# Kernel optimization log

Measured on AMD Instinct MI355X. Metric: run time of the kernel, lower is better.

Reference implementation:

```python
"""Hybrid bidirectional encoder trunk: interleaved S5 / RG-LRU token mixers, PEER product-key expert channel mixer,
DeepNorm post-LayerNorm, Gemma-3n style gated per-layer input embeddings.

Inputs:
  x_prompt (BATCH, SEQ, D_MODEL), x_sample (DEC_BATCH, DEC_SEQ, D_MODEL)
  p_prompt (DEPTH, BATCH, SEQ, PLE_DIM), p_sample (DEPTH, DEC_BATCH, DEC_SEQ, PLE_DIM)
  shared weights (see setup_inputs)
Outputs: (y_prompt (BATCH, SEQ, D_MODEL), y_sample (DEC_BATCH, DEC_SEQ, D_MODEL))
"""
import math
import jax, jax.numpy as jnp
from jax import lax

D_MODEL = 1024
BATCH = 8
SEQ = 4096
DEPTH = 2
DEC_BATCH = 16
DEC_SEQ = 2048

PLE_DIM = 256
N_MIXERS = 2
N_S5_LAYERS = (DEPTH + 1) // 2
N_RG_LAYERS = DEPTH // 2
S5_WIDTH = D_MODEL
S5_GROUP = 16
S5_GROUPS = S5_WIDTH // S5_GROUP
S5_STATE = 64
S5_DT_MIN = 1e-3
S5_DT_MAX = 1e-1
RG_WIDTH = D_MODEL
RG_BLOCKS = 4
RG_BLOCK = RG_WIDTH // RG_BLOCKS
RG_CONV = 4
RG_CONV_LEFT = 1
RG_C = 8.0
PEER_HEADS = 8
PEER_NKEYS = 128
PEER_EXPERTS = PEER_NKEYS * PEER_NKEYS
PEER_QDIM = 256
PEER_HALF = PEER_QDIM // 2
PEER_TOPK = 16
PEER_CHUNK = 512
ALPHA = (2 * DEPTH) ** 0.25
BETA = (8 * DEPTH) ** -0.25
LN_EPS = 1e-5


F32 = jnp.float32


def _layernorm(x, g, b):
    xf = x.astype(F32)
    mu = jnp.mean(xf, axis=-1, keepdims=True)
    var = jnp.mean(jnp.square(xf - mu), axis=-1, keepdims=True)
    return ((xf - mu) * lax.rsqrt(var + LN_EPS) * g.astype(F32) + b.astype(F32)).astype(x.dtype)


def _cplx_combine(left, right):
    a1r, a1i, b1r, b1i = left
    a2r, a2i, b2r, b2i = right
    return (a1r * a2r - a1i * a2i,
            a1r * a2i + a1i * a2r,
            a2r * b1r - a2i * b1i + b2r,
            a2r * b1i + a2i * b1r + b2i)


def _real_combine(left, right):
    a1, b1 = left
    a2, b2 = right
    return (a1 * a2, a2 * b1 + b2)


def _s5_direction(ug, lam_re, lam_im, log_step, b_re, b_im, c_re, c_im, reverse):
    L = ug.shape[1]
    step = jnp.exp(log_step.astype(F32))[:, None]
    lr = lam_re.astype(F32)
    li = lam_im.astype(F32)
    mag = jnp.exp(lr * step)
    ang = li * step
    ar = mag * jnp.cos(ang)
    ai = mag * jnp.sin(ang)
    den = lr * lr + li * li
    zr = ar - 1.0
    qr = (zr * lr + ai * li) / den
    qi = (ai * lr - zr * li) / den
    br = b_re.astype(F32)
    bi = b_im.astype(F32)
    bbr = qr[..., None] * br - qi[..., None] * bi
    bbi = qr[..., None] * bi + qi[..., None] * br
    bu_r = jnp.einsum('blgc,gpc->blgp', ug, bbr)
    bu_i = jnp.einsum('blgc,gpc->blgp', ug, bbi)
    a_r = jnp.broadcast_to(ar, (1, L) + ar.shape)
    a_i = jnp.broadcast_to(ai, (1, L) + ai.shape)
    _, _, h_r, h_i = lax.associative_scan(_cplx_combine, (a_r, a_i, bu_r, bu_i), reverse=reverse, axis=1)
    return (jnp.einsum('blgp,gcp->blgc', h_r, c_re.astype(F32))
            - jnp.einsum('blgp,gcp->blgc', h_i, c_im.astype(F32)))


def _s5_mixer(x, w_in, lam_re, lam_im, log_step, b_re, b_im, c_re, c_im, d_skip, w_glu):
    bsz, L, _ = x.shape
    u = (x @ w_in).astype(F32)
    ug = u.reshape(bsz, L, S5_GROUPS, S5_GROUP)
    y = (_s5_direction(ug, lam_re[0], lam_im[0], log_step[0], b_re[0], b_im[0], c_re[0], c_im[0], False)
         + _s5_direction(ug, lam_re[1], lam_im[1], log_step[1], b_re[1], b_im[1], c_re[1], c_im[1], True))
    y = y.reshape(bsz, L, S5_WIDTH) + d_skip.astype(F32) * u
    h = jax.nn.gelu(y).astype(x.dtype)
    val, gate = jnp.split(h @ w_glu, 2, axis=-1)
    return val * jax.nn.sigmoid(gate)


def _rg_direction(cf, cb, w_a, b_a, w_x, b_x, lam, reverse):
    shape = cf.shape
    r_gate = jax.nn.sigmoid(jnp.einsum('blhi,hij->blhj', cb, w_a.astype(F32)).reshape(shape) + b_a.astype(F32))
    i_gate = jax.nn.sigmoid(jnp.einsum('blhi,hij->blhj', cb, w_x.astype(F32)).reshape(shape) + b_x.astype(F32))
    log_a = -RG_C * r_gate * jax.nn.softplus(-lam.astype(F32))
    a = jnp.exp(log_a)
    b = jnp.sqrt(-jnp.expm1(2.0 * log_a)) * (i_gate * cf)
    _, h = lax.associative_scan(_real_combine, (a, b), reverse=reverse, axis=1)
    return h


def _rg_mixer(x, w_in, conv_w, conv_b, w_ga, b_ga, w_gx, b_gx, lam, w_out):
    bsz, L, _ = x.shape
    g, r = jnp.split(x @ w_in, 2, axis=-1)
    rp = jnp.pad(r, ((0, 0), (RG_CONV_LEFT, RG_CONV - 1 - RG_CONV_LEFT), (0, 0)))
    c = conv_b + sum(rp[:, k:k + L] * conv_w[k] for k in range(RG_CONV))
    cf = c.astype(F32)
    cb = cf.reshape(bsz, L, RG_BLOCKS, RG_BLOCK)
    h = (_rg_direction(cf, cb, w_ga[0], b_ga[0], w_gx[0], b_gx[0], lam[0], False)
         + _rg_direction(cf, cb, w_ga[1], b_ga[1], w_gx[1], b_gx[1], lam[1], True))
    y = h.astype(x.dtype) * jax.nn.gelu(g)
    return y @ w_out


def _peer(x, w_q, subkeys, u_tab, v_tab):
    bsz, L, D = x.shape
    T = bsz * L
    xt = x.reshape(T, D)
    q = (xt @ w_q).astype(F32).reshape(T, PEER_HEADS, 2, PEER_HALF)
    s = jnp.einsum('thcd,cnd->thcn', q, subkeys.astype(F32))
    sv, si = lax.top_k(s, PEER_TOPK)
    cand_s = (sv[:, :, 0, :, None] + sv[:, :, 1, None, :]).reshape(T, PEER_HEADS, PEER_TOPK * PEER_TOPK)
    cand_e = (si[:, :, 0, :, None] * PEER_NKEYS + si[:, :, 1, None, :]).reshape(T, PEER_HEADS, PEER_TOPK * PEER_TOPK)
    top_s, top_p = lax.top_k(cand_s, PEER_TOPK)
    experts = jnp.take_along_axis(cand_e, top_p, axis=-1).reshape(T, PEER_HEADS * PEER_TOPK)
    gates = jax.nn.softmax(top_s, axis=-1).reshape(T, PEER_HEADS * PEER_TOPK)
    chunk = math.gcd(T, PEER_CHUNK)
    n_blocks = T // chunk

    def expert_block(args):
        xc, ec, gc = args
        act = jax.nn.gelu(jnp.einsum('ckd,cd->ck', u_tab[ec], xc).astype(F32))
        return jnp.einsum('ck,ckd->cd', (gc * act).astype(xc.dtype), v_tab[ec])

    out = lax.map(expert_block, (xt.reshape(n_blocks, chunk, D),
                                 experts.reshape(n_blocks, chunk, PEER_HEADS * PEER_TOPK),
                                 gates.reshape(n_blocks, chunk, PEER_HEADS * PEER_TOPK)))
    return out.reshape(bsz, L, D)


def _trunk(x, p, s5, rg, ln, peer, ple):
    ln1_g, ln1_b, ln2_g, ln2_b = ln
    peer_w_q, peer_subkeys, peer_u, peer_v = peer
    ple_w_proj, ple_w_gate = ple
    for i in range(DEPTH):
        j = i // N_MIXERS
        if i % N_MIXERS == 0:
            mix = _s5_mixer(x, *(w[j] for w in s5))
        else:
            mix = _rg_mixer(x, *(w[j] for w in rg))
        x = _layernorm(ALPHA * x + mix, ln1_g[i], ln1_b[i])
        x = _layernorm(ALPHA * x + _peer(x, peer_w_q[i], peer_subkeys[i], peer_u[i], peer_v[i]), ln2_g[i], ln2_b[i])
        x = x + (p[i] @ ple_w_proj[i]) * jax.nn.sigmoid(x @ ple_w_gate[i])
    return x


def setup_inputs(seed: int = 0) -> dict:
    key = jax.random.key(seed)
    ks = jax.random.split(key, 40)

    def nrm(k, shape, scale):
        return jax.random.normal(k, shape, F32) * scale

    NA, NB, D = N_S5_LAYERS, N_RG_LAYERS, D_MODEL
    G, P, GC = S5_GROUPS, S5_STATE, S5_GROUP
    lam_im_base = math.pi * jnp.arange(P, dtype=F32)
    u_rg = jax.random.uniform(ks[10], (NB, 2, RG_WIDTH), F32, 0.9, 0.999)
    a_rg = u_rg ** (1.0 / RG_C)
    inputs = {
        'x_prompt': nrm(ks[0], (BATCH, SEQ, D), 1.0),
        'x_sample': nrm(ks[1], (DEC_BATCH, DEC_SEQ, D), 1.0),
        'p_prompt': nrm(ks[2], (DEPTH, BATCH, SEQ, PLE_DIM), 1.0),
        'p_sample': nrm(ks[3], (DEPTH, DEC_BATCH, DEC_SEQ, PLE_DIM), 1.0),
        's5_w_in': nrm(ks[4], (NA, D, S5_WIDTH), D ** -0.5),
        's5_lam_re': -0.5 + nrm(ks[5], (NA, 2, G, P), 0.01),
        's5_lam_im': lam_im_base + nrm(ks[6], (NA, 2, G, P), 0.01),
        's5_log_step': jax.random.uniform(ks[7], (NA, 2, G), F32, math.log(S5_DT_MIN), math.log(S5_DT_MAX)),
        's5_b_re': nrm(ks[8], (NA, 2, G, P, GC), (2 * GC) ** -0.5),
        's5_b_im': nrm(ks[9], (NA, 2, G, P, GC), (2 * GC) ** -0.5),
        's5_c_re': nrm(ks[11], (NA, 2, G, GC, P), (2 * P) ** -0.5),
        's5_c_im': nrm(ks[12], (NA, 2, G, GC, P), (2 * P) ** -0.5),
        's5_d': nrm(ks[13], (NA, S5_WIDTH), 1.0),
        's5_w_glu': jnp.concatenate([nrm(ks[14], (NA, S5_WIDTH, D), BETA * S5_WIDTH ** -0.5),
                                     nrm(ks[15], (NA, S5_WIDTH, D), S5_WIDTH ** -0.5)], axis=-1),
        'rg_w_in': nrm(ks[16], (NB, D, 2 * RG_WIDTH), D ** -0.5),
        'rg_conv_w': nrm(ks[17], (NB, RG_CONV, RG_WIDTH), RG_CONV ** -0.5),
        'rg_conv_b': nrm(ks[18], (NB, RG_WIDTH), 0.01),
        'rg_w_gate_a': nrm(ks[19], (NB, 2, RG_BLOCKS, RG_BLOCK, RG_BLOCK), RG_BLOCK ** -0.5),
        'rg_b_gate_a': nrm(ks[20], (NB, 2, RG_WIDTH), 0.01),
        'rg_w_gate_x': nrm(ks[21], (NB, 2, RG_BLOCKS, RG_BLOCK, RG_BLOCK), RG_BLOCK ** -0.5),
        'rg_b_gate_x': nrm(ks[22], (NB, 2, RG_WIDTH), 0.01),
        'rg_lambda': jnp.log(a_rg) - jnp.log1p(-a_rg),
        'rg_w_out': nrm(ks[23], (NB, RG_WIDTH, D), BETA * RG_WIDTH ** -0.5),
        'ln1_g': 1.0 + nrm(ks[24], (DEPTH, D), 0.01),
        'ln1_b': nrm(ks[25], (DEPTH, D), 0.01),
        'ln2_g': 1.0 + nrm(ks[26], (DEPTH, D), 0.01),
        'ln2_b': nrm(ks[27], (DEPTH, D), 0.01),
        'peer_w_q': nrm(ks[28], (DEPTH, D, PEER_HEADS * PEER_QDIM), D ** -0.5),
        'peer_subkeys': nrm(ks[29], (DEPTH, 2, PEER_NKEYS, PEER_HALF), PEER_HALF ** -0.5),
        'peer_u': nrm(ks[30], (DEPTH, PEER_EXPERTS, D), D ** -0.5),
        'peer_v': nrm(ks[31], (DEPTH, PEER_EXPERTS, D), BETA * PEER_HEADS ** -0.5),
        'ple_w_proj': nrm(ks[32], (DEPTH, PLE_DIM, D), PLE_DIM ** -0.5),
        'ple_w_gate': nrm(ks[33], (DEPTH, D, D), D ** -0.5),
    }
    return inputs


def reference(x_prompt, x_sample, p_prompt, p_sample,
              s5_w_in, s5_lam_re, s5_lam_im, s5_log_step, s5_b_re, s5_b_im, s5_c_re, s5_c_im, s5_d, s5_w_glu,
              rg_w_in, rg_conv_w, rg_conv_b, rg_w_gate_a, rg_b_gate_a, rg_w_gate_x, rg_b_gate_x, rg_lambda, rg_w_out,
              ln1_g, ln1_b, ln2_g, ln2_b,
              peer_w_q, peer_subkeys, peer_u, peer_v,
              ple_w_proj, ple_w_gate):
    s5 = (s5_w_in, s5_lam_re, s5_lam_im, s5_log_step, s5_b_re, s5_b_im, s5_c_re, s5_c_im, s5_d, s5_w_glu)
    rg = (rg_w_in, rg_conv_w, rg_conv_b, rg_w_gate_a, rg_b_gate_a, rg_w_gate_x, rg_b_gate_x, rg_lambda, rg_w_out)
    ln = (ln1_g, ln1_b, ln2_g, ln2_b)
    peer = (peer_w_q, peer_subkeys, peer_u, peer_v)
    ple = (ple_w_proj, ple_w_gate)
    y_prompt = _trunk(x_prompt, p_prompt, s5, rg, ln, peer, ple)
    y_sample = _trunk(x_sample, p_sample, s5, rg, ln, peer, ple)
    return (y_prompt, y_sample)
```

## Files before the change

kernel.hip:

```cpp
#include <hip/hip_runtime.h>
#include <hip/hip_cooperative_groups.h>
#include <cstdio>
namespace cg = cooperative_groups;

#ifndef COOP
#define COOP 1
#endif

typedef unsigned short u16;
typedef unsigned int u32;
using bf16x8 = __attribute__((ext_vector_type(8))) short;
using f32x4 = __attribute__((ext_vector_type(4))) float;
typedef float f2 __attribute__((ext_vector_type(2)));
typedef float v32f __attribute__((ext_vector_type(32)));
typedef float v16f __attribute__((ext_vector_type(16)));
typedef unsigned v6u __attribute__((ext_vector_type(6)));

#define DEVI __device__ __forceinline__

constexpr int TS = 32768;
constexpr float ALPHA = 1.41421356237309515f;
constexpr float LN_EPS = 1e-5f;
constexpr size_t MBy = 1ull << 20;

constexpr size_t OFF_WS5IN = 0;
constexpr size_t OFF_WGLU = 2 * MBy;
constexpr size_t OFF_WRGIN = 6 * MBy;
constexpr size_t OFF_WGATES = 10 * MBy;
constexpr size_t OFF_WRGOUT = 12 * MBy;
constexpr size_t OFF_WQ = 14 * MBy;
constexpr size_t OFF_SK = 22 * MBy;
constexpr size_t OFF_WPROJ = 23 * MBy;
constexpr size_t OFF_WPG = 24 * MBy;
constexpr size_t OFF_UB = 28 * MBy;
constexpr size_t OFF_VB = 60 * MBy;
constexpr size_t OFF_UB8 = OFF_UB;
constexpr size_t OFF_VB8 = OFF_UB + 16 * MBy;
constexpr size_t OFF_SCL = OFF_UB + 32 * MBy;
constexpr size_t OFF_ACT = 92 * MBy;
constexpr size_t OFF_XB = OFF_ACT;
constexpr size_t OFF_KEYS = OFF_ACT + 64 * MBy;
constexpr size_t OFF_IDX = OFF_ACT + 96 * MBy;
constexpr size_t OFF_GATE = OFF_ACT + 112 * MBy;
constexpr size_t OFF_SU = OFF_ACT + 128 * MBy;
constexpr size_t OFF_PB = OFF_ACT + 144 * MBy;
constexpr size_t OFF_XB2 = OFF_ACT + 192 * MBy;
constexpr size_t OFF_XIN = OFF_ACT + 256 * MBy;
constexpr size_t OFF_AP = OFF_ACT;
constexpr size_t OFF_HLOC = OFF_ACT + 104 * MBy;
constexpr size_t OFF_HB = OFF_ACT + 192 * MBy;
constexpr size_t OFF_GG = OFF_ACT;
constexpr size_t OFF_R = OFF_ACT + 64 * MBy;
constexpr size_t OFF_C = OFF_ACT + 128 * MBy;
constexpr size_t OFF_AB = OFF_ACT + 192 * MBy;
constexpr size_t OFF_AGG = OFF_ACT + 448 * MBy;
constexpr size_t OFF_CAR = OFF_ACT + 464 * MBy;
constexpr size_t OFF_BT1 = OFF_ACT + 472 * MBy;
constexpr size_t OFF_WST = OFF_BT1 + 48 * MBy;
constexpr size_t OFF_KTAB = OFF_WST + 16 * MBy;
constexpr size_t OFF_POW = OFF_KTAB + 4 * MBy;
constexpr size_t OFF_BBAR = OFF_POW + 3 * MBy;
// ... 78 lines not shown
    __syncthreads();
    if (kt + 64 < K) {
#pragma unroll
      for (int i = 0; i < 4; ++i) { ra[i] = al.load(prow + i * 32, kt + 64 + pk); rb[i] = bl.load(prow + i * 32, kt + 64 + pk); }
    }
#pragma unroll
    for (int ks = 0; ks < 2; ++ks) {
      bf16x8 af[4], bfr[4];
#pragma unroll
      for (int i = 0; i < 4; ++i) af[i] = *reinterpret_cast<const bf16x8*>(As + (wm * 64 + i * 16 + lr) * 72 + ks * 32 + lq * 8);
#pragma unroll
      for (int j = 0; j < 4; ++j) bfr[j] = *reinterpret_cast<const bf16x8*>(Bs + (wn * 64 + j * 16 + lr) * 72 + ks * 32 + lq * 8);
#pragma unroll
      for (int i = 0; i < 4; ++i)
#pragma unroll
        for (int j = 0; j < 4; ++j) acc[i][j] = __builtin_amdgcn_mfma_f32_16x16x32_bf16(af[i], bfr[j], acc[i][j], 0, 0, 0);
    }
  }
  __syncthreads();
  ep(acc);
}

typedef __attribute__((address_space(3))) unsigned lds_u32;
template <class EP>
DEVI void gemm_tile_dma(const u16* A, const int lda, const u16* Bt, const int ldb, const int K, unsigned char* smem, EP ep) {
  const int tid = threadIdx.x, lane = tid & 63, wave = tid >> 6, wm = wave >> 1, wn = wave & 1;
  const int lr = lane & 15, lq = lane >> 4;
  f32x4 acc[4][4];
#pragma unroll
  for (int i = 0; i < 4; ++i)
#pragma unroll
    for (int j = 0; j < 4; ++j) acc[i][j] = f32x4{0.f, 0.f, 0.f, 0.f};
  const int rr = lane >> 3, qq = (lane & 7) ^ rr;
  const u16* ag = A + (size_t)(wave * 32 + rr) * lda + qq * 8;
  const u16* bg = Bt + (size_t)(wave * 32 + rr) * ldb + qq * 8;
  unsigned char* wbase = smem + wave * 4096;
#define GT_ISSUE(stage, kt)                                                                                              \
  do {                                                                                                                   \
    _Pragma("unroll") for (int j = 0; j < 4; ++j) {                                                                      \
      __builtin_amdgcn_global_load_lds((const unsigned*)(ag + (size_t)j * 8 * lda + (kt)),                               \
                                       (lds_u32*)(wbase + (stage) * 32768 + j * 1024), 16, 0, 0);                        \
      __builtin_amdgcn_global_load_lds((const unsigned*)(bg + (size_t)j * 8 * ldb + (kt)),                               \
                                       (lds_u32*)(wbase + (stage) * 32768 + 16384 + j * 1024), 16, 0, 0);                \
    }                                                                                                                    \
  } while (0)
  __syncthreads();
  GT_ISSUE(0, 0);
  const int sw = lr & 7;
  int it = 0;
  for (int kt = 0; kt < K; kt += 64, ++it) {
    asm volatile("s_waitcnt vmcnt(0)" ::: "memory");
    __syncthreads();
    if (kt + 64 < K) GT_ISSUE((it + 1) & 1, kt + 64);
    const unsigned char* As = smem + (it & 1) * 32768;
    const unsigned char* Bs = As + 16384;
#pragma unroll
    for (int ks = 0; ks < 2; ++ks) {
      bf16x8 af[4], bfr[4];
      const int ch = ((ks * 4 + lq) ^ sw) * 16;
#pragma unroll
      for (int i = 0; i < 4; ++i) af[i] = *reinterpret_cast<const bf16x8*>(As + (wm * 64 + i * 16 + lr) * 128 + ch);
#pragma unroll
      for (int j = 0; j < 4; ++j) bfr[j] = *reinterpret_cast<const bf16x8*>(Bs + (wn * 64 + j * 16 + lr) * 128 + ch);
      __builtin_amdgcn_s_setprio(1);
#pragma unroll
      for (int i = 0; i < 4; ++i)
#pragma unroll
        for (int j = 0; j < 4; ++j) acc[i][j] = __builtin_amdgcn_mfma_f32_16x16x32_bf16(af[i], bfr[j], acc[i][j], 0, 0, 0);
      __builtin_amdgcn_s_setprio(0);
    }
  }
#undef GT_ISSUE
  __syncthreads();
  ep(acc);
}

DEVI bool tile_map(int it, int nmt, int nnt, int& mt, int& nt) {
  const int xcd = blockIdx.x & 7, j = blockIdx.x >> 3;
  const int per = gridDim.x >> 3;
  const int slot = it * per + j;
  const int S = (slot >> 6) * 8 + xcd;
  const int nsn = nnt >> 3, nsm = nmt >> 3;
  if (S >= nsn * nsm) return false;
  const int sm = S / nsn, sn = S - sm * nsn;
  const int w = slot & 63;
  mt = sm * 8 + (w >> 3);
  nt = sn * 8 + (w & 7);
  return true;
}

template <int PERM>
DEVI void cvt_wt(const float* W, int K, int N, u16* out, int a0, int a1) {
  const int gsz = gridDim.x * 256, gtid = blockIdx.x * 256 + threadIdx.x;
  const int total = N * (K >> 3);
  for (int i = gtid; i < total; i += gsz) {
    const int n = i % N, kv = i / N;
// ... 58 lines not shown
      const float br = p.in[8][(size_t)i * 16 + c], bi = p.in[9][(size_t)i * 16 + c];
      BBAR[(size_t)i * 16 + c] = float2{qr * br - qi * bi, qr * bi + qi * br};
    }
  }
}

DEVI float s5_kterm(const Params& p, const float2* POW, const float2* BBAR, int d, int g, int n, int c, int cp) {
  const int dg = d * 64 + g;
  const float* cr = p.in[10] + ((size_t)dg * 16 + c) * 64;
  const float* ci = p.in[11] + ((size_t)dg * 16 + c) * 64;
  const float2* E = POW + ((size_t)dg * 33 + n) * 64;
  const float2* BB = BBAR + (size_t)dg * 64 * 16 + cp;
  float s = 0.f;
#pragma unroll 8
  for (int pp = 0; pp < 64; ++pp) {
    const float2 e = E[pp], bb = BB[pp * 16];
    const float Cr = cr[pp], Ci = ci[pp];
    const float cer = Cr * e.x - Ci * e.y, cei = Cr * e.y + Ci * e.x;
    s += cer * bb.x - cei * bb.y;
  }
  return s;
}

DEVI void phase_setup2(const Params& p) {
  unsigned char* ws = p.ws;
  const int gsz = gridDim.x * 256, gtid = blockIdx.x * 256 + threadIdx.x;
  const float2* POW = (const float2*)(ws + OFF_POW);
  const float2* BBAR = (const float2*)(ws + OFF_BBAR);
  float* KTAB = (float*)(ws + OFF_KTAB);
  u16* WST = (u16*)(ws + OFF_WST);
  u16* BT1 = (u16*)(ws + OFF_BT1);
  for (int i = gtid; i < 64 * 63 * 256; i += gsz) {
    const int cp = i & 15, c = (i >> 4) & 15, ti = (i >> 8) % 63, g = i / (63 * 256);
    const int tau = ti - 31;
    float s = 0.f;
    if (tau >= 0) s += s5_kterm(p, POW, BBAR, 0, g, tau, c, cp);
    if (tau <= 0) s += s5_kterm(p, POW, BBAR, 1, g, -tau, c, cp);
    KTAB[i] = s;
  }
  for (int i = gtid; i < 64 * 256 * 64; i += gsz) {
    const int kv = i & 63, np = (i >> 6) & 255, g = i >> 14;
    const int d = np >> 7, ri = (np >> 6) & 1, pp = np & 63, s = kv >> 1, c0 = (kv & 1) * 8;
    const int npow = d ? s : 31 - s;
    const float2 e = POW[((size_t)(d * 64 + g) * 33 + npow) * 64 + pp];
    float v[8];
#pragma unroll
    for (int j = 0; j < 8; ++j) {
// ... 21 lines not shown
}

DEVI void phase_setup3(const Params& p) {
  cvt_plain(p.in[0], (u16*)(p.ws + OFF_XIN), (size_t)TS * 1024 / 8);
  const int gsz = gridDim.x * 256, gtid = blockIdx.x * 256 + threadIdx.x;
  const float* KTAB = (const float*)(p.ws + OFF_KTAB);
  u16* BT1 = (u16*)(p.ws + OFF_BT1);
  for (int i = gtid; i < 64 * 512 * 64; i += gsz) {
    const int kv = i & 63, n = (i >> 6) & 511, g = i >> 15;
    const int t = n >> 4, c = n & 15, s = kv >> 1, c0 = (kv & 1) * 8;
    const float* src = KTAB + (((size_t)g * 63 + (t - s + 31)) * 16 + c) * 16 + c0;
    float v[8];
#pragma unroll
    for (int j = 0; j < 8; ++j) v[j] = src[j];
    *reinterpret_cast<uint4*>(BT1 + ((size_t)g * 512 + n) * 768 + kv * 8) = pack8(v);
  }
}

DEVI void phase_s5_in(const Params& p, int s, unsigned char* smem) {
  const u16* XIN = (const u16*)(p.ws + OFF_XIN);
  const u16* Wt = (const u16*)(p.ws + OFF_WS5IN);
  u16* AP = (u16*)(p.ws + OFF_AP);
  const int lane = threadIdx.x & 63, wave = threadIdx.x >> 6, wm = wave >> 1, wn = wave & 1;
  for (int it = 0, mt, nt; tile_map(it, 256, 8, mt, nt); ++it) {
    const int m0 = mt * 128, n0 = nt * 128;
    gemm_tile_dma(XIN + (size_t)m0 * 1024, 1024, Wt + (size_t)n0 * 1024, 1024, 1024, smem, [&](f32x4 (&acc)[4][4]) {
#pragma unroll
      for (int i = 0; i < 4; ++i)
#pragma unroll
        for (int j = 0; j < 4; ++j)
#pragma unroll
          for (int r = 0; r < 4; ++r) {
            const int row = m0 + wm * 64 + i * 16 + (lane >> 4) * 4 + r;
            const int col = n0 + wn * 64 + j * 16 + (lane & 15);
            AP[((size_t)(col >> 4) * 1024 + (row >> 5)) * 768 + (row & 31) * 16 + (col & 15)] = f2bf(acc[i][j][r]);
          }
    });
  }
}

DEVI void phase_s5_state(const Params& p, unsigned char* smem) {
  const u16* AP = (const u16*)(p.ws + OFF_AP);
  const u16* WST = (const u16*)(p.ws + OFF_WST);
  float* HLOC = (float*)(p.ws + OFF_HLOC);
  const int lane = threadIdx.x & 63, wave = threadIdx.x >> 6, wm = wave >> 1, wn = wave & 1;
  for (int tile = blockIdx.x; tile < 64 * 16; tile += gridDim.x) {
    const int g = tile >> 4, m0 = ((tile >> 1) & 7) * 128, n0 = (tile & 1) * 128;
    gemm_tile_dma(AP + ((size_t)g * 1024 + m0) * 768, 768, WST + ((size_t)g * 256 + n0) * 512, 512, 512, smem, [&](f32x4 (&acc)[4][4]) {
#pragma unroll
      for (int i = 0; i < 4; ++i)
#pragma unroll
        for (int j = 0; j < 4; ++j)
#pragma unroll
          for (int r = 0; r < 4; ++r) {
            const int row = m0 + wm * 64 + i * 16 + (lane >> 4) * 4 + r;
            const int col = n0 + wn * 64 + j * 16 + (lane & 15);
            HLOC[((size_t)g * 1024 + row) * 256 + col] = acc[i][j][r];
          }
    });
  }
// ... 37 lines not shown
      const float dv = dsk[g * 16 + (lane & 15)];
#pragma unroll
      for (int i = 0; i < 4; ++i)
#pragma unroll
        for (int j = 0; j < 4; ++j)
#pragma unroll
          for (int r = 0; r < 4; ++r) {
            const int chunk = m0 + wm * 64 + i * 16 + (lane >> 4) * 4 + r;
            const int n = n0 + wn * 64 + j * 16 + (lane & 15);
            const float u = bf2f(AP[((size_t)g * 1024 + chunk) * 768 + n]);
            const float y = acc[i][j][r] + dv * u;
            HB[((size_t)chunk * 32 + (n >> 4)) * 1024 + g * 16 + (lane & 15)] = f2bf(gelu_(y));
          }
    });
  }
}

DEVI void phase_s5_glu(const Params& p, int s, unsigned char* smem) {
  const u16* HB = (const u16*)(p.ws + OFF_HB);
  const u16* Wt = (const u16*)(p.ws + OFF_WGLU);
  const float* Xin = p.in[s];
  float* Xo = p.out + (size_t)s * TS * 1024;
  const int lane = threadIdx.x & 63, wave = threadIdx.x >> 6, wm = wave >> 1, wn = wave & 1;
  for (int it = 0, mt, nt; tile_map(it, 256, 16, mt, nt); ++it) {
    const int m0 = mt * 128, n0 = nt * 128;
    gemm_tile_dma(HB + (size_t)m0 * 1024, 1024, Wt + (size_t)n0 * 1024, 1024, 1024, smem, [&](f32x4 (&acc)[4][4]) {
#pragma unroll
      for (int i = 0; i < 4; ++i)
#pragma unroll
        for (int jj = 0; jj < 4; jj += 2)
#pragma unroll
          for (int r = 0; r < 4; ++r) {
            const int row = m0 + wm * 64 + i * 16 + (lane >> 4) * 4 + r;
            const int nb = n0 + wn * 64 + jj * 16;
            const int o = (nb >> 5) * 16 + (lane & 15);
            const float mix = acc[i][jj][r] * sigmoid_(acc[i][jj + 1][r]);
            const size_t idx = (size_t)row * 1024 + o;
            Xo[idx] = ALPHA * Xin[idx] + mix;
          }
    });
  }
}

DEVI void phase_ln1_tables(const Params& p, int s, int layer, unsigned char* smem) {
  float* X = p.out + (size_t)s * TS * 1024;
  u16* XB = (u16*)(p.ws + OFF_XB);
  const float* gam = p.in[23] + layer * 1024;
  const float* bet = p.in[24] + layer * 1024;
  const int lane = threadIdx.x & 63, wave = threadIdx.x >> 6;
  for (int t = blockIdx.x * 4 + wave; t < TS; t += gridDim.x * 4) {
    float4 v[4];
#pragma unroll
    for (int i = 0; i < 4; ++i) v[i] = *reinterpret_cast<const float4*>(X + (size_t)t * 1024 + i * 256 + lane * 4);
    float sm = 0.f;
#pragma unroll
    for (int i = 0; i < 4; ++i) sm += v[i].x + v[i].y + v[i].z + v[i].w;
#pragma unroll
    for (int m = 32; m >= 1; m >>= 1) sm += __shfl_xor(sm, m);
    const float mu = sm * (1.f / 1024.f);
    float sq = 0.f;
#pragma unroll
    for (int i = 0; i < 4; ++i) {
      const float a = v[i].x - mu, b = v[i].y - mu, c = v[i].z - mu, d = v[i].w - mu;
      sq += a * a + b * b + c * c + d * d;
    }
#pragma unroll
    for (int m = 32; m >= 1; m >>= 1) sq += __shfl_xor(sq, m);
    const float rs = rsqrtf(sq * (1.f / 1024.f) + LN_EPS);
#pragma unroll
    for (int i = 0; i < 4; ++i) {
      const int c0 = i * 256 + lane * 4;
      const float4 g4 = *reinterpret_cast<const float4*>(gam + c0);
      const float4 b4 = *reinterpret_cast<const float4*>(bet + c0);
      float4 o;
      o.x = (v[i].x - mu) * rs * g4.x + b4.x; o.y = (v[i].y - mu) * rs * g4.y + b4.y;
      o.z = (v[i].z - mu) * rs * g4.z + b4.z; o.w = (v[i].w - mu) * rs * g4.w + b4.w;
      *reinterpret_cast<float4*>(X + (size_t)t * 1024 + c0) = o;
      uint2 pk; pk.x = pack2(o.x, o.y); pk.y = pack2(o.z, o.w);
      *reinterpret_cast<uint2*>(XB + (size_t)t * 1024 + c0) = pk;
    }
  }
  float* SCL = (float*)(p.ws + OFF_SCL);
  float* lds = reinterpret_cast<float*>(smem) + (threadIdx.x & 63) + (threadIdx.x >> 6) * 2048;
  int srck[32];
  {
    v16f ra, rb;
#pragma unroll
    for (int j = 0; j < 16; ++j) { ra[j] = (j < 8) ? 0.125f * j : 1.f + 0.125f * (j - 8); rb[j] = (j < 8) ? 2.f + 0.25f * j : 4.f + 0.5f * (j - 8); }
    const v6u pk = __builtin_amdgcn_cvt_scalef32_2xpk16_fp6_f32(ra, rb, 1.0f);
    const v32f dd = __builtin_amdgcn_cvt_scalef32_pk32_f32_fp6(pk, 1.0f);
#pragma unroll
    for (int k = 0; k < 32; ++k) {
      const float v = dd[k];
      const float fi = v < 1.f ? v * 8.f : (v < 2.f ? 8.f + (v - 1.f) * 8.f : (v < 4.f ? 16.f + (v - 2.f) * 4.f : 24.f + (v - 4.f) * 2.f));
      srck[k] = ((int)(fi + 0.5f)) & 31;
    }
  }
  const int ll = lane & 31, hs = lane >> 5;
  for (int r2 = blockIdx.x * 4 + wave; r2 < 16384; r2 += gridDim.x * 4) {
    const int r = r2 * 2 + hs;
    const int tab = r >> 14, row = r & 16383;
    const float4* sp = reinterpret_cast<const float4*>(p.in[29 + tab] + ((size_t)layer * 16384 + row) * 1024 + ll * 32);
    float s[32];
#pragma unroll
    for (int j = 0; j < 8; ++j) { const float4 a = sp[j]; s[4 * j] = a.x; s[4 * j + 1] = a.y; s[4 * j + 2] = a.z; s[4 * j + 3] = a.w; }
    float am = 0.f;
#pragma unroll
    for (int k = 0; k < 32; ++k) am = fmaxf(am, fabsf(s[k]));
#pragma unroll
    for (int m = 16; m >= 1; m >>= 1) am = fmaxf(am, __shfl_xor(am, m));
    const float sc = am > 0.f ? 7.5f / am : 1.f;
    const float inv = am > 0.f ? am * (1.f / 7.5f) : 1.f;
#pragma unroll
    for (int k = 0; k < 32; ++k) lds[srck[k] * 64] = s[k] * sc;
    v16f ia, ib;
#pragma unroll
    for (int j = 0; j < 16; ++j) { ia[j] = lds[j * 64]; ib[j] = lds[(16 + j) * 64]; }
    const v6u pk = __builtin_amdgcn_cvt_scalef32_2xpk16_fp6_f32(ia, ib, 1.0f);
    unsigned char* dst = p.ws + (tab ? OFF_VB8 : OFF_UB8) + (size_t)row * 768;
    *reinterpret_cast<uint4*>(dst + ll * 16) = uint4{pk[0], pk[1], pk[2], pk[3]};
    *reinterpret_cast<uint2*>(dst + 512 + ll * 8) = uint2{pk[4], pk[5]};
    if (ll == 0) SCL[tab * 16384 + row] = inv;
  }
}

DEVI u32 enc_key(float s, int n) {
  u32 b = __float_as_uint(s);
  u32 srt = (b & 0x80000000u) ? ~b : (b | 0x80000000u);
  return (srt & ~127u) | (u32)(127 - n);
}
DEVI float dec_key(u32 key, int& n) {
  n = 127 - (int)(key & 127u);
  u32 srt = key & ~127u;
  u32 b = (srt & 0x80000000u) ? (srt & 0x7fffffffu) : ~srt;
  return __uint_as_float(b);
}

DEVI void phase_peer_q(const Params& p, int layer, unsigned char* smem) {
  const u16* XB = (const u16*)(p.ws + OFF_XB);
  const u16* Wt = (const u16*)(p.ws + OFF_WQ) + (size_t)layer * 2048 * 1024;
  const u16* SK = (const u16*)(p.ws + OFF_SK) + (size_t)layer * 2 * 128 * 128;
  u32* KEYS = (u32*)(p.ws + OFF_KEYS);
// ... 52 lines not shown
#pragma unroll
          for (int k = 0; k < 16; ++k) {
            const u32 hi = max(top[k], v);
            v = min(top[k], v);
            top[k] = hi;
          }
        }
        uint4* dst = reinterpret_cast<uint4*>(KEYS + ((size_t)(m0 + tid) * 16 + hc) * 16);
        dst[0] = uint4{top[0], top[1], top[2], top[3]};
        dst[1] = uint4{top[4], top[5], top[6], top[7]};
        dst[2] = uint4{top[8], top[9], top[10], top[11]};
        dst[3] = uint4{top[12], top[13], top[14], top[15]};
      }
    });
  }
}

DEVI void phase_peer_route(const Params& p, int s, int layer) {
  cvt_plain(p.in[2 + s] + (size_t)layer * TS * 256, (u16*)(p.ws + OFF_PB), (size_t)TS * 256 / 8);
  const u32* KEYS = (const u32*)(p.ws + OFF_KEYS);
  int* IDX = (int*)(p.ws + OFF_IDX);
  float* GATE = (float*)(p.ws + OFF_GATE);
  float* SU = (float*)(p.ws + OFF_SU);
  const float* SCL = (const float*)(p.ws + OFF_SCL);
  const int gsz = gridDim.x * 256, gtid = blockIdx.x * 256 + threadIdx.x;
  for (int i = gtid; i < TS * 8; i += gsz) {
    const uint4* src = reinterpret_cast<const uint4*>(KEYS + (size_t)i * 32);
    u32 kk[32];
#pragma unroll
    for (int q = 0; q < 8; ++q) { const uint4 w = src[q]; kk[q * 4] = w.x; kk[q * 4 + 1] = w.y; kk[q * 4 + 2] = w.z; kk[q * 4 + 3] = w.w; }
    float s0[16], s1[16]; int i0[16], i1[16];
#pragma unroll
    for (int k = 0; k < 16; ++k) { s0[k] = dec_key(kk[k], i0[k]); s1[k] = dec_key(kk[16 + k], i1[k]); }
    float top[16];
#pragma unroll
    for (int k = 0; k < 16; ++k) top[k] = -3.0e38f;
#pragma unroll
    for (int k1 = 0; k1 < 16; ++k1)
#pragma unroll
      for (int k2 = 0; k2 < 16; ++k2)
        if ((k1 + 1) * (k2 + 1) <= 16) {
          float v = s0[k1] + s1[k2];
#pragma unroll
          for (int k = 0; k < 16; ++k) {
            const float hi = fmaxf(top[k], v);
            v = fminf(top[k], v);
            top[k] = hi;
// ... 31 lines not shown
  const unsigned char* r = base + (size_t)ei * 768;
  const uint4 a = *reinterpret_cast<const uint4*>(r + ll * 16);
  const uint2 b = *reinterpret_cast<const uint2*>(r + 512 + ll * 8);
  v6u pk; pk[0] = a.x; pk[1] = a.y; pk[2] = a.z; pk[3] = a.w; pk[4] = b.x; pk[5] = b.y;
  return __builtin_amdgcn_cvt_scalef32_pk32_f32_fp6(pk, 1.0f);
}

struct Raw6 { uint4 a; uint2 b; };
DEVI Raw6 ld_raw6(const unsigned char* base, int ei, int ll) {
  const unsigned char* r = base + (size_t)ei * 768;
  Raw6 o;
  o.a = *reinterpret_cast<const uint4*>(r + ll * 16);
  o.b = *reinterpret_cast<const uint2*>(r + 512 + ll * 8);
  return o;
}
DEVI v32f dec6(const Raw6& r) {
  v6u pk; pk[0] = r.a.x; pk[1] = r.a.y; pk[2] = r.a.z; pk[3] = r.a.w; pk[4] = r.b.x; pk[5] = r.b.y;
  return __builtin_amdgcn_cvt_scalef32_pk32_f32_fp6(pk, 1.0f);
}

DEVI void phase_peer_gather(const Params& p, int s, int layer) {
  float* X = p.out + (size_t)s * TS * 1024;
  u16* XB = (u16*)(p.ws + OFF_XB);
  const unsigned char* Ub = p.ws + OFF_UB8;
  const unsigned char* Vb = p.ws + OFF_VB8;
  const int* IDX = (const int*)(p.ws + OFF_IDX);
  const float* GATE = (const float*)(p.ws + OFF_GATE);
  const float* SU = (const float*)(p.ws + OFF_SU);
  const float* gam = p.in[25] + layer * 1024;
  const float* bet = p.in[26] + layer * 1024;
  const int lane = threadIdx.x & 63, wave = threadIdx.x >> 6;
  const int ll = lane & 31, hs = lane >> 5;
  const bool b4 = lane & 16, b3 = lane & 8;
  for (int t = blockIdx.x * 4 + wave; t < TS; t += gridDim.x * 4) {
    float x[32], o[32];
    {
      const float4* xp = reinterpret_cast<const float4*>(X + (size_t)t * 1024 + ll * 32);
#pragma unroll
      for (int j = 0; j < 8; ++j) { const float4 a = xp[j]; x[4 * j] = a.x; x[4 * j + 1] = a.y; x[4 * j + 2] = a.z; x[4 * j + 3] = a.w; }
    }
#pragma unroll
    for (int k = 0; k < 32; ++k) o[k] = 0.f;
    const int iv0 = IDX[(size_t)t * 128 + lane], iv1 = IDX[(size_t)t * 128 + 64 + lane];
    const float gv0 = GATE[(size_t)t * 128 + lane], gv1 = GATE[(size_t)t * 128 + 64 + lane];
    const float su0 = SU[(size_t)t * 128 + lane], su1 = SU[(size_t)t * 128 + 64 + lane];
    for (int e0 = 0; e0 < 128; e0 += 8) {
      const bool lo = e0 < 64;
      const int ivs = lo ? iv0 : iv1;
// ... 98 lines not shown
        for (int j = 0; j < 4; ++j)
#pragma unroll
          for (int r = 0; r < 4; ++r) {
            const int row = m0 + wm * 64 + i * 16 + (lane >> 4) * 4 + r;
            const int col = n0 + wn * 64 + j * 16 + (lane & 15);
            const u32 w = pk[i][j][r >> 1];
            const float sg = (r & 1) ? bfhi(w) : bflo(w);
            const size_t idx = (size_t)row * 1024 + col;
            const float v = X[idx] + acc[i][j][r] * sg;
            X[idx] = v;
            if (layer == 0) XB2[idx] = f2bf(v);
          }
    });
  }
  if (layer == 1 && s == 0) cvt_plain(p.in[1], (u16*)(p.ws + OFF_XIN), (size_t)TS * 1024 / 8);
}

DEVI void phase_rg_in(const Params& p, int s, unsigned char* smem) {
  const u16* XB2 = (const u16*)(p.ws + OFF_XB2);
  const u16* Wt = (const u16*)(p.ws + OFF_WRGIN);
  u16* GG = (u16*)(p.ws + OFF_GG);
  u16* R = (u16*)(p.ws + OFF_R);
  const int lane = threadIdx.x & 63, wave = threadIdx.x >> 6, wm = wave >> 1, wn = wave & 1;
  for (int it = 0, mt, nt; tile_map(it, 256, 16, mt, nt); ++it) {
    const int m0 = mt * 128, n0 = nt * 128;
    gemm_tile_dma(XB2 + (size_t)m0 * 1024, 1024, Wt + (size_t)n0 * 1024, 1024, 1024, smem, [&](f32x4 (&acc)[4][4]) {
#pragma unroll
      for (int i = 0; i < 4; ++i)
#pragma unroll
        for (int j = 0; j < 4; ++j)
#pragma unroll
          for (int r = 0; r < 4; ++r) {
            const int row = m0 + wm * 64 + i * 16 + (lane >> 4) * 4 + r;
            const int col = n0 + wn * 64 + j * 16 + (lane & 15);
            if (n0 < 1024) GG[(size_t)row * 1024 + col] = f2bf(gelu_(acc[i][j][r]));
            else R[(size_t)row * 1024 + col - 1024] = f2bf(acc[i][j][r]);
          }
    });
  }
}

DEVI void phase_rg_conv(const Params& p, int s) {
  const int L = s ? 2048 : 4096;
  const u16* R = (const u16*)(p.ws + OFF_R);
  u16* C = (u16*)(p.ws + OFF_C);
  const float* cw = p.in[15];
  const float* cb = p.in[16];
  const int gsz = gridDim.x * 256, gtid = blockIdx.x * 256 + threadIdx.x;
  for (int i = gtid; i < TS * 128; i += gsz) {
    const int t = i >> 7, cv = (i & 127) * 8;
    const int pos = t & (L - 1);
    float acc[8];
#pragma unroll
    for (int j = 0; j < 8; ++j) acc[j] = cb[cv + j];
#pragma unroll
    for (int k = 0; k < 4; ++k) {
      const int pp = pos + k - 1;
      if (pp >= 0 && pp < L) {
        float rv[8];
        unpack8(*reinterpret_cast<const uint4*>(R + (size_t)(t + k - 1) * 1024 + cv), rv);
#pragma unroll
// ... 93 lines not shown
    float h = CAR[((size_t)chunk) * 1024 + ch];
#pragma unroll
    for (int k = 0; k < 32; ++k) {
      const u32 w = AB[((size_t)(c0 + k) * 2 + 0) * 1024 + ch];
      h = __expf(bflo(w)) * h + bfhi(w);
      hf[k] = h;
    }
    h = CAR[((size_t)1024 + chunk) * 1024 + ch];
#pragma unroll
    for (int k = 31; k >= 0; --k) {
      const u32 w = AB[((size_t)(c0 + k) * 2 + 1) * 1024 + ch];
      h = __expf(bflo(w)) * h + bfhi(w);
      const size_t idx = (size_t)(c0 + k) * 1024 + ch;
      Y[idx] = f2bf((hf[k] + h) * bf2f(GG[idx]));
    }
  }
}

DEVI void phase_rg_out(const Params& p, int s, unsigned char* smem) {
  float* X = p.out + (size_t)s * TS * 1024;
  const u16* Y = (const u16*)(p.ws + OFF_R);
  const u16* Wt = (const u16*)(p.ws + OFF_WRGOUT);
  const int lane = threadIdx.x & 63, wave = threadIdx.x >> 6, wm = wave >> 1, wn = wave & 1;
  for (int it = 0, mt, nt; tile_map(it, 256, 8, mt, nt); ++it) {
    const int m0 = mt * 128, n0 = nt * 128;
    gemm_tile_dma(Y + (size_t)m0 * 1024, 1024, Wt + (size_t)n0 * 1024, 1024, 1024, smem, [&](f32x4 (&acc)[4][4]) {
#pragma unroll
      for (int i = 0; i < 4; ++i)
#pragma unroll
        for (int j = 0; j < 4; ++j)
#pragma unroll
          for (int r = 0; r < 4; ++r) {
            const int row = m0 + wm * 64 + i * 16 + (lane >> 4) * 4 + r;
            const int col = n0 + wn * 64 + j * 16 + (lane & 15);
            const size_t idx = (size_t)row * 1024 + col;
            X[idx] = ALPHA * X[idx] + acc[i][j][r];
          }
    });
  }
}

constexpr int NPS = 22;
constexpr int NSETUP = 3;
constexpr int NPHASE = NSETUP + 2 * NPS;

template <int PH>
DEVI void run_phase(const Params& p, unsigned char* smem) {
  if constexpr (PH == 0) {
    phase_setup(p);
  } else if constexpr (PH == 1) {
    phase_setup2(p);
  } else if constexpr (PH == 2) {
    phase_setup3(p);
  } else {
    constexpr int s = (PH - NSETUP) / NPS, q = (PH - NSETUP) % NPS;
    if constexpr (q == 0) phase_s5_in(p, s, smem);
    else if constexpr (q == 1) phase_s5_state(p, smem);
    else if constexpr (q == 2) phase_s5_cscan(p, s);
    else if constexpr (q == 3) phase_s5_main(p, smem);
    else if constexpr (q == 4) phase_s5_glu(p, s, smem);
    else if constexpr (q == 5) phase_ln1_tables(p, s, 0, smem);
    else if constexpr (q == 6) phase_peer_q(p, 0, smem);
    else if constexpr (q == 7) phase_peer_route(p, s, 0);
    else if constexpr (q == 8) phase_peer_gather(p, s, 0);
    else if constexpr (q == 9) phase_ple(p, s, 0, smem);
    else if constexpr (q == 10) phase_rg_in(p, s, smem);
    else if constexpr (q == 11) phase_rg_conv(p, s);
    else if constexpr (q == 12) phase_rg_gates(p, smem);
    else if constexpr (q == 13) phase_rg_agg(p);
    else if constexpr (q == 14) phase_rg_carry(p, s);
    else if constexpr (q == 15) phase_rg_final(p);
    else if constexpr (q == 16) phase_rg_out(p, s, smem);
    else if constexpr (q == 17) phase_ln1_tables(p, s, 1, smem);
    else if constexpr (q == 18) phase_peer_q(p, 1, smem);
// ... 132 lines not shown
```

Baseline: 9.027 ms.

## Prefetch next GEMM tile across tiles, transpose MFMA epilogues, precompute PEER tables once

The DMA GEMM tile can now start the global-to-LDS load of the next tile's first K-slab during the last K iteration of the current tile, so the pipeline no longer drains between tiles in the s5_in, s5_glu, rg_in and rg_out phases. Those GEMMs also swap the MFMA operands so each lane holds four consecutive output columns, which turns scalar epilogue stores into packed uint2/float4 vector stores. The fp6 PEER expert tables for both layers are built once during setup and kept at per-layer offsets, rather than rebuilt inside the per-sample phase. The costs are more workspace layout coupling and shared-LDS hazards from skipping the trailing barrier when a prefetch is in flight.

```diff
diff --git a/kernel.hip b/kernel.hip
--- a/kernel.hip
+++ b/kernel.hip
@@ -34,9 +34,10 @@
 constexpr size_t OFF_WPG = 24 * MBy;
 constexpr size_t OFF_UB = 28 * MBy;
 constexpr size_t OFF_VB = 60 * MBy;
+constexpr size_t TB_STRIDE = 26 * MBy;
 constexpr size_t OFF_UB8 = OFF_UB;
-constexpr size_t OFF_VB8 = OFF_UB + 16 * MBy;
-constexpr size_t OFF_SCL = OFF_UB + 32 * MBy;
+constexpr size_t OFF_VB8 = OFF_UB + 12 * MBy;
+constexpr size_t OFF_SCL = OFF_UB + 24 * MBy;
 constexpr size_t OFF_ACT = 92 * MBy;
 constexpr size_t OFF_XB = OFF_ACT;
 constexpr size_t OFF_KEYS = OFF_ACT + 64 * MBy;
@@ -161,8 +162,9 @@
 }
 
 typedef __attribute__((address_space(3))) unsigned lds_u32;
-template <class EP>
-DEVI void gemm_tile_dma(const u16* A, const int lda, const u16* Bt, const int ldb, const int K, unsigned char* smem, EP ep) {
+template <bool TR = false, class EP>
+DEVI void gemm_tile_dma(const u16* A, const int lda, const u16* Bt, const int ldb, const int K, unsigned char* smem, EP ep,
+                        const u16* An = nullptr, const u16* Bn = nullptr, const bool pre = false) {
   const int tid = threadIdx.x, lane = tid & 63, wave = tid >> 6, wm = wave >> 1, wn = wave & 1;
   const int lr = lane & 15, lq = lane >> 4;
   f32x4 acc[4][4];
@@ -171,26 +173,30 @@
 #pragma unroll
     for (int j = 0; j < 4; ++j) acc[i][j] = f32x4{0.f, 0.f, 0.f, 0.f};
   const int rr = lane >> 3, qq = (lane & 7) ^ rr;
-  const u16* ag = A + (size_t)(wave * 32 + rr) * lda + qq * 8;
-  const u16* bg = Bt + (size_t)(wave * 32 + rr) * ldb + qq * 8;
+  const size_t aoff = (size_t)(wave * 32 + rr) * lda + qq * 8, boff = (size_t)(wave * 32 + rr) * ldb + qq * 8;
+  const u16* ag = A + aoff;
+  const u16* bg = Bt + boff;
   unsigned char* wbase = smem + wave * 4096;
-#define GT_ISSUE(stage, kt)                                                                                              \
+#define GT_ISSUE(AP_, BP_, stage, kt)                                                                                    \
   do {                                                                                                                   \
     _Pragma("unroll") for (int j = 0; j < 4; ++j) {                                                                      \
-      __builtin_amdgcn_global_load_lds((const unsigned*)(ag + (size_t)j * 8 * lda + (kt)),                               \
+      __builtin_amdgcn_global_load_lds((const unsigned*)((AP_) + (size_t)j * 8 * lda + (kt)),                            \
                                        (lds_u32*)(wbase + (stage) * 32768 + j * 1024), 16, 0, 0);                        \
-      __builtin_amdgcn_global_load_lds((const unsigned*)(bg + (size_t)j * 8 * ldb + (kt)),                               \
+      __builtin_amdgcn_global_load_lds((const unsigned*)((BP_) + (size_t)j * 8 * ldb + (kt)),                            \
                                        (lds_u32*)(wbase + (stage) * 32768 + 16384 + j * 1024), 16, 0, 0);                \
     }                                                                                                                    \
   } while (0)
-  __syncthreads();
-  GT_ISSUE(0, 0);
+  if (!pre) {
+    __syncthreads();
+    GT_ISSUE(ag, bg, 0, 0);
+  }
   const int sw = lr & 7;
   int it = 0;
   for (int kt = 0; kt < K; kt += 64, ++it) {
     asm volatile("s_waitcnt vmcnt(0)" ::: "memory");
     __syncthreads();
-    if (kt + 64 < K) GT_ISSUE((it + 1) & 1, kt + 64);
+    if (kt + 64 < K) GT_ISSUE(ag, bg, (it + 1) & 1, kt + 64);
+    else if (An != nullptr) GT_ISSUE(An + aoff, Bn + boff, 0, 0);
     const unsigned char* As = smem + (it & 1) * 32768;
     const unsigned char* Bs = As + 16384;
 #pragma unroll
@@ -205,12 +211,14 @@
 #pragma unroll
       for (int i = 0; i < 4; ++i)
 #pragma unroll
-        for (int j = 0; j < 4; ++j) acc[i][j] = __builtin_amdgcn_mfma_f32_16x16x32_bf16(af[i], bfr[j], acc[i][j], 0, 0, 0);
+        for (int j = 0; j < 4; ++j)
+          acc[i][j] = TR ? __builtin_amdgcn_mfma_f32_16x16x32_bf16(bfr[j], af[i], acc[i][j], 0, 0, 0)
+                         : __builtin_amdgcn_mfma_f32_16x16x32_bf16(af[i], bfr[j], acc[i][j], 0, 0, 0);
       __builtin_amdgcn_s_setprio(0);
     }
   }
 #undef GT_ISSUE
-  __syncthreads();
+  if (An == nullptr) __syncthreads();
   ep(acc);
 }
 
@@ -315,7 +323,11 @@
   return s;
 }
 
-DEVI void phase_setup2(const Params& p) {
+DEVI void phase_tables(const Params& p, int layer, unsigned char* smem);
+
+DEVI void phase_setup2(const Params& p, unsigned char* smem) {
+  phase_tables(p, 0, smem);
+  phase_tables(p, 1, smem);
   unsigned char* ws = p.ws;
   const int gsz = gridDim.x * 256, gtid = blockIdx.x * 256 + threadIdx.x;
   const float2* POW = (const float2*)(ws + OFF_POW);
@@ -383,20 +395,23 @@
   const u16* Wt = (const u16*)(p.ws + OFF_WS5IN);
   u16* AP = (u16*)(p.ws + OFF_AP);
   const int lane = threadIdx.x & 63, wave = threadIdx.x >> 6, wm = wave >> 1, wn = wave & 1;
+  bool pre_ = false;
   for (int it = 0, mt, nt; tile_map(it, 256, 8, mt, nt); ++it) {
+    int mtn, ntn;
+    const bool nxt_ = tile_map(it + 1, 256, 8, mtn, ntn);
     const int m0 = mt * 128, n0 = nt * 128;
-    gemm_tile_dma(XIN + (size_t)m0 * 1024, 1024, Wt + (size_t)n0 * 1024, 1024, 1024, smem, [&](f32x4 (&acc)[4][4]) {
+    gemm_tile_dma<true>(XIN + (size_t)m0 * 1024, 1024, Wt + (size_t)n0 * 1024, 1024, 1024, smem, [&](f32x4 (&acc)[4][4]) {
 #pragma unroll
       for (int i = 0; i < 4; ++i)
 #pragma unroll
-        for (int j = 0; j < 4; ++j)
-#pragma unroll
-          for (int r = 0; r < 4; ++r) {
-            const int row = m0 + wm * 64 + i * 16 + (lane >> 4) * 4 + r;
-            const int col = n0 + wn * 64 + j * 16 + (lane & 15);
-            AP[((size_t)(col >> 4) * 1024 + (row >> 5)) * 768 + (row & 31) * 16 + (col & 15)] = f2bf(acc[i][j][r]);
-          }
-    });
+        for (int j = 0; j < 4; ++j) {
+          const int row = m0 + wm * 64 + i * 16 + (lane & 15);
+          const int col = n0 + wn * 64 + j * 16 + (lane >> 4) * 4;
+          uint2 w; w.x = pack2(acc[i][j][0], acc[i][j][1]); w.y = pack2(acc[i][j][2], acc[i][j][3]);
+          *reinterpret_cast<uint2*>(AP + ((size_t)(col >> 4) * 1024 + (row >> 5)) * 768 + (row & 31) * 16 + (col & 15)) = w;
+        }
+    }, nxt_ ? (XIN + (size_t)(mtn * 128) * 1024) : nullptr, nxt_ ? (Wt + (size_t)(ntn * 128) * 1024) : nullptr, pre_);
+    pre_ = nxt_;
   }
 }
 
@@ -480,23 +495,30 @@
   const float* Xin = p.in[s];
   float* Xo = p.out + (size_t)s * TS * 1024;
   const int lane = threadIdx.x & 63, wave = threadIdx.x >> 6, wm = wave >> 1, wn = wave & 1;
+  bool pre_ = false;
   for (int it = 0, mt, nt; tile_map(it, 256, 16, mt, nt); ++it) {
+    int mtn, ntn;
+    const bool nxt_ = tile_map(it + 1, 256, 16, mtn, ntn);
     const int m0 = mt * 128, n0 = nt * 128;
-    gemm_tile_dma(HB + (size_t)m0 * 1024, 1024, Wt + (size_t)n0 * 1024, 1024, 1024, smem, [&](f32x4 (&acc)[4][4]) {
+    gemm_tile_dma<true>(HB + (size_t)m0 * 1024, 1024, Wt + (size_t)n0 * 1024, 1024, 1024, smem, [&](f32x4 (&acc)[4][4]) {
 #pragma unroll
       for (int i = 0; i < 4; ++i)
 #pragma unroll
-        for (int jj = 0; jj < 4; jj += 2)
-#pragma unroll
-          for (int r = 0; r < 4; ++r) {
-            const int row = m0 + wm * 64 + i * 16 + (lane >> 4) * 4 + r;
-            const int nb = n0 + wn * 64 + jj * 16;
-            const int o = (nb >> 5) * 16 + (lane & 15);
-            const float mix = acc[i][jj][r] * sigmoid_(acc[i][jj + 1][r]);
-            const size_t idx = (size_t)row * 1024 + o;
-            Xo[idx] = ALPHA * Xin[idx] + mix;
-          }
-    });
+        for (int jj = 0; jj < 4; jj += 2) {
+          const int row = m0 + wm * 64 + i * 16 + (lane & 15);
+          const int nb = n0 + wn * 64 + jj * 16;
+          const int o = (nb >> 5) * 16 + (lane >> 4) * 4;
+          const size_t idx = (size_t)row * 1024 + o;
+          const float4 xi = *reinterpret_cast<const float4*>(Xin + idx);
+          float4 v;
+          v.x = ALPHA * xi.x + acc[i][jj][0] * sigmoid_(acc[i][jj + 1][0]);
+          v.y = ALPHA * xi.y + acc[i][jj][1] * sigmoid_(acc[i][jj + 1][1]);
+          v.z = ALPHA * xi.z + acc[i][jj][2] * sigmoid_(acc[i][jj + 1][2]);
+          v.w = ALPHA * xi.w + acc[i][jj][3] * sigmoid_(acc[i][jj + 1][3]);
+          *reinterpret_cast<float4*>(Xo + idx) = v;
+        }
+    }, nxt_ ? (HB + (size_t)(mtn * 128) * 1024) : nullptr, nxt_ ? (Wt + (size_t)(ntn * 128) * 1024) : nullptr, pre_);
+    pre_ = nxt_;
   }
 }
 
@@ -538,7 +560,11 @@
       *reinterpret_cast<uint2*>(XB + (size_t)t * 1024 + c0) = pk;
     }
   }
-  float* SCL = (float*)(p.ws + OFF_SCL);
+}
+
+DEVI void phase_tables(const Params& p, int layer, unsigned char* smem) {
+  const int lane = threadIdx.x & 63, wave = threadIdx.x >> 6;
+  float* SCL = (float*)(p.ws + OFF_SCL + (size_t)layer * TB_STRIDE);
   float* lds = reinterpret_cast<float*>(smem) + (threadIdx.x & 63) + (threadIdx.x >> 6) * 2048;
   int srck[32];
   {
@@ -575,7 +601,7 @@
 #pragma unroll
     for (int j = 0; j < 16; ++j) { ia[j] = lds[j * 64]; ib[j] = lds[(16 + j) * 64]; }
     const v6u pk = __builtin_amdgcn_cvt_scalef32_2xpk16_fp6_f32(ia, ib, 1.0f);
-    unsigned char* dst = p.ws + (tab ? OFF_VB8 : OFF_UB8) + (size_t)row * 768;
+    unsigned char* dst = p.ws + (size_t)layer * TB_STRIDE + (tab ? OFF_VB8 : OFF_UB8) + (size_t)row * 768;
     *reinterpret_cast<uint4*>(dst + ll * 16) = uint4{pk[0], pk[1], pk[2], pk[3]};
     *reinterpret_cast<uint2*>(dst + 512 + ll * 8) = uint2{pk[4], pk[5]};
     if (ll == 0) SCL[tab * 16384 + row] = inv;
@@ -674,7 +700,7 @@
   int* IDX = (int*)(p.ws + OFF_IDX);
   float* GATE = (float*)(p.ws + OFF_GATE);
   float* SU = (float*)(p.ws + OFF_SU);
-  const float* SCL = (const float*)(p.ws + OFF_SCL);
+  const float* SCL = (const float*)(p.ws + OFF_SCL + (size_t)layer * TB_STRIDE);
   const int gsz = gridDim.x * 256, gtid = blockIdx.x * 256 + threadIdx.x;
   for (int i = gtid; i < TS * 8; i += gsz) {
     const uint4* src = reinterpret_cast<const uint4*>(KEYS + (size_t)i * 32);
@@ -752,8 +778,8 @@
 DEVI void phase_peer_gather(const Params& p, int s, int layer) {
   float* X = p.out + (size_t)s * TS * 1024;
   u16* XB = (u16*)(p.ws + OFF_XB);
-  const unsigned char* Ub = p.ws + OFF_UB8;
-  const unsigned char* Vb = p.ws + OFF_VB8;
+  const unsigned char* Ub = p.ws + OFF_UB8 + (size_t)layer * TB_STRIDE;
+  const unsigned char* Vb = p.ws + OFF_VB8 + (size_t)layer * TB_STRIDE;
   const int* IDX = (const int*)(p.ws + OFF_IDX);
   const float* GATE = (const float*)(p.ws + OFF_GATE);
   const float* SU = (const float*)(p.ws + OFF_SU);
@@ -898,21 +924,29 @@
   u16* GG = (u16*)(p.ws + OFF_GG);
   u16* R = (u16*)(p.ws + OFF_R);
   const int lane = threadIdx.x & 63, wave = threadIdx.x >> 6, wm = wave >> 1, wn = wave & 1;
+  bool pre_ = false;
   for (int it = 0, mt, nt; tile_map(it, 256, 16, mt, nt); ++it) {
+    int mtn, ntn;
+    const bool nxt_ = tile_map(it + 1, 256, 16, mtn, ntn);
     const int m0 = mt * 128, n0 = nt * 128;
-    gemm_tile_dma(XB2 + (size_t)m0 * 1024, 1024, Wt + (size_t)n0 * 1024, 1024, 1024, smem, [&](f32x4 (&acc)[4][4]) {
+    gemm_tile_dma<true>(XB2 + (size_t)m0 * 1024, 1024, Wt + (size_t)n0 * 1024, 1024, 1024, smem, [&](f32x4 (&acc)[4][4]) {
 #pragma unroll
       for (int i = 0; i < 4; ++i)
 #pragma unroll
-        for (int j = 0; j < 4; ++j)
-#pragma unroll
-          for (int r = 0; r < 4; ++r) {
-            const int row = m0 + wm * 64 + i * 16 + (lane >> 4) * 4 + r;
-            const int col = n0 + wn * 64 + j * 16 + (lane & 15);
-            if (n0 < 1024) GG[(size_t)row * 1024 + col] = f2bf(gelu_(acc[i][j][r]));
-            else R[(size_t)row * 1024 + col - 1024] = f2bf(acc[i][j][r]);
+        for (int j = 0; j < 4; ++j) {
+          const int row = m0 + wm * 64 + i * 16 + (lane & 15);
+          const int col = n0 + wn * 64 + j * 16 + (lane >> 4) * 4;
+          uint2 w;
+          if (n0 < 1024) {
+            w.x = pack2(gelu_(acc[i][j][0]), gelu_(acc[i][j][1])); w.y = pack2(gelu_(acc[i][j][2]), gelu_(acc[i][j][3]));
+            *reinterpret_cast<uint2*>(GG + (size_t)row * 1024 + col) = w;
+          } else {
+            w.x = pack2(acc[i][j][0], acc[i][j][1]); w.y = pack2(acc[i][j][2], acc[i][j][3]);
+            *reinterpret_cast<uint2*>(R + (size_t)row * 1024 + col - 1024) = w;
           }
-    });
+        }
+    }, nxt_ ? (XB2 + (size_t)(mtn * 128) * 1024) : nullptr, nxt_ ? (Wt + (size_t)(ntn * 128) * 1024) : nullptr, pre_);
+    pre_ = nxt_;
   }
 }
 
@@ -1052,21 +1086,25 @@
   const u16* Y = (const u16*)(p.ws + OFF_R);
   const u16* Wt = (const u16*)(p.ws + OFF_WRGOUT);
   const int lane = threadIdx.x & 63, wave = threadIdx.x >> 6, wm = wave >> 1, wn = wave & 1;
+  bool pre_ = false;
   for (int it = 0, mt, nt; tile_map(it, 256, 8, mt, nt); ++it) {
+    int mtn, ntn;
+    const bool nxt_ = tile_map(it + 1, 256, 8, mtn, ntn);
     const int m0 = mt * 128, n0 = nt * 128;
-    gemm_tile_dma(Y + (size_t)m0 * 1024, 1024, Wt + (size_t)n0 * 1024, 1024, 1024, smem, [&](f32x4 (&acc)[4][4]) {
+    gemm_tile_dma<true>(Y + (size_t)m0 * 1024, 1024, Wt + (size_t)n0 * 1024, 1024, 1024, smem, [&](f32x4 (&acc)[4][4]) {
 #pragma unroll
       for (int i = 0; i < 4; ++i)
 #pragma unroll
-        for (int j = 0; j < 4; ++j)
-#pragma unroll
-          for (int r = 0; r < 4; ++r) {
-            const int row = m0 + wm * 64 + i * 16 + (lane >> 4) * 4 + r;
-            const int col = n0 + wn * 64 + j * 16 + (lane & 15);
-            const size_t idx = (size_t)row * 1024 + col;
-            X[idx] = ALPHA * X[idx] + acc[i][j][r];
-          }
-    });
+        for (int j = 0; j < 4; ++j) {
+          const int row = m0 + wm * 64 + i * 16 + (lane & 15);
+          const int col = n0 + wn * 64 + j * 16 + (lane >> 4) * 4;
+          float4* xp = reinterpret_cast<float4*>(X + (size_t)row * 1024 + col);
+          float4 v = *xp;
+          v.x = ALPHA * v.x + acc[i][j][0]; v.y = ALPHA * v.y + acc[i][j][1]; v.z = ALPHA * v.z + acc[i][j][2]; v.w = ALPHA * v.w + acc[i][j][3];
+          *xp = v;
+        }
+    }, nxt_ ? (Y + (size_t)(mtn * 128) * 1024) : nullptr, nxt_ ? (Wt + (size_t)(ntn * 128) * 1024) : nullptr, pre_);
+    pre_ = nxt_;
   }
 }
 
@@ -1079,7 +1117,7 @@
   if constexpr (PH == 0) {
     phase_setup(p);
   } else if constexpr (PH == 1) {
-    phase_setup2(p);
+    phase_setup2(p, smem);
   } else if constexpr (PH == 2) {
     phase_setup3(p);
   } else {
```

Result: no change. 8.897 ms (-1.4%).
